# Kernel tuning notes

Hardware: AMD Instinct MI355X
Metric: run time of the kernel (lower is better)

Reference implementation:

```python
"""Hybrid decoder trunk: 4 layers of an interleaved + parallel hybrid with Hymba-style meta tokens.

Even layers: RG-LRU (Griffin) and chunked gated linear attention (GLA) run as parallel head
groups behind one combined input projection and one output projection. Odd layers: multi-head
latent attention (DeepSeek-V3 MLA) with a decoupled rotary key. Every branch is gated
Mamba-block style by a SiLU path of its own width. Pre-RMSNorm, plain residual adds, final RMSNorm.

Inputs : x (BATCH, SEQ, D_MODEL) float32, positions (BATCH, SEQ) int32, learned parameters.
Output : (BATCH, SEQ, D_MODEL); the 16 prepended meta tokens are dropped.
"""
import jax, jax.numpy as jnp
from jax import lax
import numpy as np

D_MODEL = 1024
BATCH = 8
SEQ = 2048
DEPTH = 4

N_META = 16
EPS = 1e-6
RNN_WIDTH = D_MODEL
RNN_BLOCKS = 8
RNN_BLOCK = RNN_WIDTH // RNN_BLOCKS
CONV_WIDTH = 4
RGLRU_C = 8.0
GLA_HEADS = 4
GLA_DK = D_MODEL // 2 // GLA_HEADS
GLA_DV = D_MODEL // GLA_HEADS
GLA_GATE_RANK = 16
GLA_TAU = 16.0
GLA_CHUNK = 64
MLA_HEADS = 16
MLA_NOPE = 64
MLA_ROPE = 32
MLA_V = 64
MLA_Q_RANK = D_MODEL // 2
MLA_KV_RANK = D_MODEL // 4
ROPE_BASE = 10000.0
Q_BLOCK = 128

N_AB = (DEPTH + 1) // 2
N_C = DEPTH // 2

EVEN_SPLITS = (RNN_WIDTH, RNN_WIDTH, GLA_HEADS * GLA_DK, GLA_HEADS * GLA_DK,
               GLA_HEADS * GLA_DV, GLA_GATE_RANK, GLA_HEADS * GLA_DV)
EVEN_IN = sum(EVEN_SPLITS)
EVEN_MIX = RNN_WIDTH + GLA_HEADS * GLA_DV
ODD_SPLITS = (MLA_Q_RANK, MLA_KV_RANK, MLA_ROPE, MLA_HEADS * MLA_V)
ODD_IN = sum(ODD_SPLITS)
ODD_MIX = MLA_HEADS * MLA_V


def _split(t, sizes):
    idx = np.cumsum(sizes)[:-1].tolist()
    return jnp.split(t, idx, axis=-1)


def rmsnorm(x, g):
    xf = x.astype(jnp.float32)
    y = xf * lax.rsqrt(jnp.mean(xf * xf, axis=-1, keepdims=True) + EPS)
    return (y * g.astype(jnp.float32)).astype(x.dtype)


def apply_rope(x, cos, sin):
    xf = x.astype(jnp.float32)
    x1, x2 = jnp.split(xf, 2, axis=-1)
    return jnp.concatenate([x1 * cos - x2 * sin, x2 * cos + x1 * sin], axis=-1).astype(x.dtype)


def causal_conv(x, w, b):
    T = x.shape[1]
    xp = jnp.pad(x, ((0, 0), (CONV_WIDTH - 1, 0), (0, 0)))
    y = xp[:, 0:T] * w[0]
    for k in range(1, CONV_WIDTH):
        y = y + xp[:, k:k + T] * w[k]
    return y + b


def rglru(x, gate_a_w, gate_a_b, gate_x_w, gate_x_b, lam):
    B, T, _ = x.shape
    xf = x.astype(jnp.float32)
    xb = xf.reshape(B, T, RNN_BLOCKS, RNN_BLOCK)
    r = jax.nn.sigmoid(jnp.einsum('btgi,gij->btgj', xb, gate_a_w.astype(jnp.float32)).reshape(B, T, RNN_WIDTH)
                       + gate_a_b.astype(jnp.float32))
    i = jax.nn.sigmoid(jnp.einsum('btgi,gij->btgj', xb, gate_x_w.astype(jnp.float32)).reshape(B, T, RNN_WIDTH)
                       + gate_x_b.astype(jnp.float32))
    log_a = -RGLRU_C * r * jax.nn.softplus(-lam.astype(jnp.float32))
    a = jnp.exp(log_a)
    u = jnp.sqrt(-jnp.expm1(2.0 * log_a)) * (i * xf)

    def combine(e1, e2):
        a1, b1 = e1
        a2, b2 = e2
        return a1 * a2, a2 * b1 + b2

    _, h = lax.associative_scan(combine, (a, u), axis=1)
    return h.astype(x.dtype)


def gla_chunked(q, k, v, log_alpha):
    B, T, H, DK = q.shape
    DV = v.shape[-1]
    dtype = v.dtype
    pad = (-N_META) % GLA_CHUNK
    padf = lambda t: jnp.pad(t.astype(jnp.float32), ((0, 0), (pad, 0), (0, 0), (0, 0)))
    q, k, v, la = padf(q), padf(k), padf(v), padf(log_alpha)
    Tp = T + pad
    N = Tp // GLA_CHUNK

    def chunks(t):
        return t.reshape(B, N, GLA_CHUNK, H, t.shape[-1]).transpose(1, 0, 3, 2, 4)

    q, k, v, la = chunks(q), chunks(k), chunks(v), chunks(la)
    b = jnp.cumsum(la, axis=3)
    b_last = b[:, :, :, -1:, :]
    q_dec = q * jnp.exp(b)
    k_inv = k * jnp.exp(-b)
    k_end = k * jnp.exp(b_last - b)
    causal = jnp.tril(jnp.ones((GLA_CHUNK, GLA_CHUNK), dtype=bool))
    s = jnp.where(causal, jnp.einsum('nbhcd,nbhsd->nbhcs', q_dec, k_inv), 0.0)
    o_intra = jnp.einsum('nbhcs,nbhse->nbhce', s, v)

    def step(S, inp):
        qd, ke, vv, bl = inp
        o = jnp.einsum('bhcd,bhde->bhce', qd, S)
        S = jnp.exp(bl)[:, :, 0, :, None] * S + jnp.einsum('bhcd,bhce->bhde', ke, vv)
        return S, o

    S0 = jnp.zeros((B, H, DK, DV), jnp.float32)
    _, o_inter = lax.scan(step, S0, (q_dec, k_end, v, b_last))
    o = (o_intra + o_inter).transpose(1, 0, 3, 2, 4).reshape(B, Tp, H, DV)[:, pad:]
    return o.astype(dtype)


def ab_mixer(h, w_in, conv_w, conv_b, gate_a_w, gate_a_b, gate_x_w, gate_x_b, lam,
             alpha_w, alpha_b, gla_norm, w_out):
    B, T, _ = h.shape
    xa, ga, q, k, v, ad, gb = _split(h @ w_in, EVEN_SPLITS)
    ya = rglru(causal_conv(xa, conv_w, conv_b), gate_a_w, gate_a_b, gate_x_w, gate_x_b, lam)
    ya = ya * jax.nn.silu(ga)
    q = q.reshape(B, T, GLA_HEADS, GLA_DK) * (GLA_DK ** -0.5)
    k = k.reshape(B, T, GLA_HEADS, GLA_DK)
    v = v.reshape(B, T, GLA_HEADS, GLA_DV)
    log_alpha = jax.nn.log_sigmoid((ad @ alpha_w + alpha_b).astype(jnp.float32)) / GLA_TAU
    log_alpha = log_alpha.reshape(B, T, GLA_HEADS, GLA_DK)
    ob = rmsnorm(gla_chunked(q, k, v, log_alpha), gla_norm).reshape(B, T, GLA_HEADS * GLA_DV)
    ob = ob * jax.nn.silu(gb)
    return jnp.concatenate([ya, ob], axis=-1) @ w_out


def causal_mla_attention(q_nope, q_rope, k_nope, k_rope, v):
    T = q_nope.shape[1]
    Tp = -(-T // Q_BLOCK) * Q_BLOCK
    padt = lambda t: jnp.pad(t, ((0, 0), (0, Tp - T)) + ((0, 0),) * (t.ndim - 2))
    q_nope, q_rope, k_nope, k_rope, v = map(padt, (q_nope, q_rope, k_nope, k_rope, v))
    scale = (MLA_NOPE + MLA_ROPE) ** -0.5
    outs = []
    for n in range(Tp // Q_BLOCK):
        q0, q1 = n * Q_BLOCK, (n + 1) * Q_BLOCK
        s = (jnp.einsum('bqhd,bkhd->bhqk', q_nope[:, q0:q1], k_nope[:, :q1])
             + jnp.einsum('bqhr,bkr->bhqk', q_rope[:, q0:q1], k_rope[:, :q1]))
        s = s.astype(jnp.float32) * scale
        qi = jnp.arange(q0, q1)[:, None]
        ki = jnp.arange(q1)[None, :]
        s = jnp.where(ki <= qi, s, -jnp.inf)
        p = jax.nn.softmax(s, axis=-1).astype(v.dtype)
        outs.append(jnp.einsum('bhqk,bkhd->bqhd', p, v[:, :q1]))
    return jnp.concatenate(outs, axis=1)[:, :T]


def mla_mixer(h, w_in, q_norm, w_q_up, kv_norm, w_kv_up, w_out, cos, sin):
    B, T, _ = h.shape
    cq, ckv, k_rope, gate = _split(h @ w_in, ODD_SPLITS)
    q = (rmsnorm(cq, q_norm) @ w_q_up).reshape(B, T, MLA_HEADS, MLA_NOPE + MLA_ROPE)
    q_nope, q_rope = q[..., :MLA_NOPE], q[..., MLA_NOPE:]
    kv = (rmsnorm(ckv, kv_norm) @ w_kv_up).reshape(B, T, MLA_HEADS, MLA_NOPE + MLA_V)
    k_nope, v = kv[..., :MLA_NOPE], kv[..., MLA_NOPE:]
    q_rope = apply_rope(q_rope, cos[:, :, None, :], sin[:, :, None, :])
    k_rope = apply_rope(k_rope, cos, sin)
    o = causal_mla_attention(q_nope, q_rope, k_nope, k_rope, v).reshape(B, T, ODD_MIX)
    return (o * jax.nn.silu(gate)) @ w_out


def setup_inputs(seed: int = 0) -> dict:
    key = jax.random.key(seed)
    ks = iter(jax.random.split(key, 32))
    nrm = lambda shape, scale: jax.random.normal(next(ks), shape, jnp.float32) * scale
    u = jax.random.uniform(next(ks), (N_AB, RNN_WIDTH), jnp.float32, 0.9, 0.999)
    s = u ** (1.0 / RGLRU_C)
    lam = jnp.log(s) - jnp.log1p(-s)
    return {
        "x": nrm((BATCH, SEQ, D_MODEL), 1.0),
        "positions": jnp.broadcast_to(jnp.arange(SEQ, dtype=jnp.int32)[None], (BATCH, SEQ)),
        "meta_tokens": nrm((N_META, D_MODEL), 1.0),
        "ab_norm": 1.0 + nrm((N_AB, D_MODEL), 0.1),
        "ab_w_in": nrm((N_AB, D_MODEL, EVEN_IN), D_MODEL ** -0.5),
        "ab_conv_w": nrm((N_AB, CONV_WIDTH, RNN_WIDTH), CONV_WIDTH ** -0.5),
        "ab_conv_b": nrm((N_AB, RNN_WIDTH), 0.01),
        "ab_gate_a_w": nrm((N_AB, RNN_BLOCKS, RNN_BLOCK, RNN_BLOCK), RNN_BLOCK ** -0.5),
        "ab_gate_a_b": nrm((N_AB, RNN_WIDTH), 0.01),
        "ab_gate_x_w": nrm((N_AB, RNN_BLOCKS, RNN_BLOCK, RNN_BLOCK), RNN_BLOCK ** -0.5),
        "ab_gate_x_b": nrm((N_AB, RNN_WIDTH), 0.01),
        "ab_lru_lambda": lam,
        "ab_alpha_w": nrm((N_AB, GLA_GATE_RANK, GLA_HEADS * GLA_DK), GLA_GATE_RANK ** -0.5),
        "ab_alpha_b": nrm((N_AB, GLA_HEADS * GLA_DK), 0.1),
        "ab_gla_norm": 1.0 + nrm((N_AB, GLA_DV), 0.1),
        "ab_w_out": nrm((N_AB, EVEN_MIX, D_MODEL), EVEN_MIX ** -0.5),
        "c_norm": 1.0 + nrm((N_C, D_MODEL), 0.1),
        "c_w_in": nrm((N_C, D_MODEL, ODD_IN), D_MODEL ** -0.5),
        "c_q_norm": 1.0 + nrm((N_C, MLA_Q_RANK), 0.1),
        "c_w_q_up": nrm((N_C, MLA_Q_RANK, MLA_HEADS * (MLA_NOPE + MLA_ROPE)), MLA_Q_RANK ** -0.5),
        "c_kv_norm": 1.0 + nrm((N_C, MLA_KV_RANK), 0.1),
        "c_w_kv_up": nrm((N_C, MLA_KV_RANK, MLA_HEADS * (MLA_NOPE + MLA_V)), MLA_KV_RANK ** -0.5),
        "c_w_out": nrm((N_C, ODD_MIX, D_MODEL), ODD_MIX ** -0.5),
        "final_norm": 1.0 + nrm((D_MODEL,), 0.1),
    }


def reference(x, positions, meta_tokens, ab_norm, ab_w_in, ab_conv_w, ab_conv_b, ab_gate_a_w,
              ab_gate_a_b, ab_gate_x_w, ab_gate_x_b, ab_lru_lambda, ab_alpha_w, ab_alpha_b,
              ab_gla_norm, ab_w_out, c_norm, c_w_in, c_q_norm, c_w_q_up, c_kv_norm, c_w_kv_up,
              c_w_out, final_norm):
    B = x.shape[0]
    meta = jnp.broadcast_to(meta_tokens.astype(x.dtype)[None], (B, N_META, D_MODEL))
    h = jnp.concatenate([meta, x], axis=1)
    meta_pos = jnp.broadcast_to(jnp.arange(N_META, dtype=positions.dtype)[None], (B, N_META))
    pos = jnp.concatenate([meta_pos, positions + N_META], axis=1)
    inv_freq = ROPE_BASE ** (-jnp.arange(0, MLA_ROPE, 2, dtype=jnp.float32) / MLA_ROPE)
    ang = pos.astype(jnp.float32)[..., None] * inv_freq
    cos, sin = jnp.cos(ang), jnp.sin(ang)
    for layer in range(DEPTH):
        j = layer // 2
        if layer % 2 == 0:
            h = h + ab_mixer(rmsnorm(h, ab_norm[j]), ab_w_in[j], ab_conv_w[j], ab_conv_b[j],
                             ab_gate_a_w[j], ab_gate_a_b[j], ab_gate_x_w[j], ab_gate_x_b[j],
                             ab_lru_lambda[j], ab_alpha_w[j], ab_alpha_b[j], ab_gla_norm[j],
                             ab_w_out[j])
        else:
            h = h + mla_mixer(rmsnorm(h, c_norm[j]), c_w_in[j], c_q_norm[j], c_w_q_up[j],
                              c_kv_norm[j], c_w_kv_up[j], c_w_out[j], cos, sin)
    h = rmsnorm(h, final_norm)
    return h[:, N_META:]
```

## Files before the change

### kernel.hip

```cpp
#include <hip/hip_runtime.h>
#include <hip/hip_cooperative_groups.h>
#include <cstdio>
#include <cmath>
namespace cg = cooperative_groups;

typedef unsigned short bf16_t;
typedef short bf16x8 __attribute__((ext_vector_type(8)));
typedef float f32x4 __attribute__((ext_vector_type(4)));
typedef unsigned u32x4 __attribute__((ext_vector_type(4)));
typedef unsigned u32x2 __attribute__((ext_vector_type(2)));

constexpr int T_ = 2064;
constexpr int M_ = 8 * T_;
constexpr int TP_ = 2112;
constexpr float EPS_ = 1e-6f;
constexpr int SMEM_BYTES = 75776;
constexpr float QSCALE_MLA = 0.10206207261596575f * 1.4426950408889634f;

constexpr size_t W_PER_J = 11796480;
constexpr size_t W_IN_E = 0, W_OUT_E = 5373952, W_IN_O = 7471104, W_Q = 9437184, W_KV = 10223616, W_O = 10747904;

struct Params {
  const float* x; const int* positions; const float* meta;
  const float *ab_norm, *ab_w_in, *ab_conv_w, *ab_conv_b, *ab_gate_a_w, *ab_gate_a_b, *ab_gate_x_w, *ab_gate_x_b,
// ... 45 lines not shown
  w.W = (bf16_t*)opaque_ptr((unsigned char*)p.out);
  return w;
}

__device__ __forceinline__ unsigned cvt_pk_bf16(float lo, float hi) {
  unsigned r; asm("v_cvt_pk_bf16_f32 %0, %1, %2" : "=v"(r) : "v"(lo), "v"(hi)); return r;
}
__device__ __forceinline__ float bf2f(bf16_t v) { return __uint_as_float(((unsigned)v) << 16); }
__device__ __forceinline__ float bflo(unsigned v) { return __uint_as_float(v << 16); }
__device__ __forceinline__ float bfhi(unsigned v) { return __uint_as_float(v & 0xffff0000u); }
__device__ __forceinline__ bf16_t f2bf(float f) { return (bf16_t)(cvt_pk_bf16(f, 0.f) & 0xffffu); }
__device__ __forceinline__ float sigmoidf_(float x) { return 1.f / (1.f + __expf(-x)); }
__device__ __forceinline__ float siluf_(float x) { return x / (1.f + __expf(-x)); }
__device__ __forceinline__ bf16x8 as_bf16x8(u32x4 v) { return __builtin_bit_cast(bf16x8, v); }
__device__ __forceinline__ int opaque_tid() { int t = threadIdx.x; asm volatile("" : "+v"(t)); return t; }
__device__ __forceinline__ int opaque_bid() { int t = blockIdx.x; asm volatile("" : "+s"(t)); return t; }
#define MFMA16(a, b, c) __builtin_amdgcn_mfma_f32_16x16x32_bf16((a), (b), (c), 0, 0, 0)

__shared__ __attribute__((aligned(16))) unsigned char smem[SMEM_BYTES + 16];

#define XB_TMO      128
#define XB_XCNT(j)  (256  + 64 * (j))
#define XB_XSUB(j)  (1280 + 64 * (j))
#define XB_XGEN(j)  (2304 + 64 * (j))
#define XB_TOP      3328
#define XB_TOPGEN   3392
#define XCD_BAR_WORDS 3456
#define XB_SPIN_CAP (1u << 18)
#define LAS __attribute__((address_space(3)))
constexpr size_t BAR_OFF = 260046848;
// ... 235 lines not shown
#pragma unroll
    for (int ni = 0; ni < 4; ++ni)
#pragma unroll
      for (int ti = 0; ti < 4; ++ti) {
        const size_t off = (size_t)(tokw + ti * 16) * 1024 + nw + ni * 16 + 4 * lq;
        const u32x2 hi = *(const u32x2*)(ws.HHI + off), lo = *(const u32x2*)(ws.HLO + off);
        const float h0 = bflo(hi.x) + bflo(lo.x) + acc[ni][ti][0], h1 = bfhi(hi.x) + bfhi(lo.x) + acc[ni][ti][1];
        const float h2 = bflo(hi.y) + bflo(lo.y) + acc[ni][ti][2], h3 = bfhi(hi.y) + bfhi(lo.y) + acc[ni][ti][3];
        u32x2 nh; nh.x = cvt_pk_bf16(h0, h1); nh.y = cvt_pk_bf16(h2, h3);
        u32x2 nl; nl.x = cvt_pk_bf16(h0 - bflo(nh.x), h1 - bfhi(nh.x)); nl.y = cvt_pk_bf16(h2 - bflo(nh.y), h3 - bfhi(nh.y));
        if (!dry) { *(u32x2*)(ws.HHI + off) = nh; *(u32x2*)(ws.HLO + off) = nl; }
      }
  }
}

template <bool RS, int EPI>
__device__ __forceinline__ void gemm_stream(const WS& ws, const bf16_t* A0, const bf16_t* A1, int lda, int ktsplit, int kstride,
                                            const bf16_t* __restrict__ W, int K, float invK, int ntn, int ntiles, int bid, bool dry) {
  bf16_t* As = (bf16_t*)smem;
  bf16_t* Bs = As + 2 * 128 * 72;
  float* rsl = (float*)(smem + 73728);
  const int tid = opaque_tid(), lane = tid & 63, w = tid >> 6, wm = w >> 1, wn = w & 1, lr = lane & 15, lq = lane >> 4;
  const int G = gridDim.x;
  const int nk = K >> 6;
  if (bid >= ntiles) return;
  const int my_tiles = (ntiles - 1 - bid) / G + 1;
  const int S = my_tiles * nk;
  f32x4 acc[4][4];
#pragma unroll
  for (int a = 0; a < 4; ++a)
#pragma unroll
    for (int b = 0; b < 4; ++b) acc[a][b] = (f32x4){0.f, 0.f, 0.f, 0.f};
  u32x4 ra0[4], rb0[4], ra1[4], rb1[4];
  float ss[4] = {0.f, 0.f, 0.f, 0.f};
  int l_id = bid, l_kt = 0, st_kt = 0, c_id = bid, c_kt = 0;

  auto issue = [&](u32x4 (&ra)[4], u32x4 (&rb)[4]) {
    const int mt = l_id / ntn, nt = l_id - mt * ntn;
    const bf16_t* A = (l_kt < ktsplit) ? A0 : A1;
    const int kk = (l_kt < ktsplit) ? l_kt : l_kt - ktsplit;
    const bf16_t* ap = A + (size_t)(mt * 128 + (tid >> 3)) * lda + kk * kstride + (tid & 7) * 8;
    const bf16_t* wp = W + (size_t)(nt * 128 + (tid >> 3)) * K + l_kt * 64 + (tid & 7) * 8;
#pragma unroll
    for (int i = 0; i < 4; ++i) {
      ra[i] = *(const u32x4*)(ap + (size_t)i * 32 * lda);
      rb[i] = *(const u32x4*)(wp + (size_t)i * 32 * K);
    }
    if (++l_kt == nk) { l_kt = 0; l_id += G; }
  };
  auto store = [&](const u32x4 (&ra)[4], const u32x4 (&rb)[4], int buf) {
    bf16_t* Ab = As + buf * 128 * 72;
    bf16_t* Bb = Bs + buf * 128 * 72;
#pragma unroll
    for (int i = 0; i < 4; ++i) {
      if (RS) {
        float s = 0.f, v;
        v = bflo(ra[i].x); s += v * v; v = bfhi(ra[i].x); s += v * v;
        v = bflo(ra[i].y); s += v * v; v = bfhi(ra[i].y); s += v * v;
        v = bflo(ra[i].z); s += v * v; v = bfhi(ra[i].z); s += v * v;
        v = bflo(ra[i].w); s += v * v; v = bfhi(ra[i].w); s += v * v;
        ss[i] += s;
      }
      *(u32x4*)(Ab + ((tid >> 3) + 32 * i) * 72 + (tid & 7) * 8) = ra[i];
      *(u32x4*)(Bb + ((tid >> 3) + 32 * i) * 72 + (tid & 7) * 8) = rb[i];
    }
    if (RS) {
      if (++st_kt == nk) {
        st_kt = 0;
#pragma unroll
        for (int i = 0; i < 4; ++i) {
          float s = ss[i];
          s += __shfl_xor(s, 1); s += __shfl_xor(s, 2); s += __shfl_xor(s, 4);
          if ((tid & 7) == 0) rsl[(tid >> 3) + 32 * i] = rsqrtf(s * invK + EPS_);
          ss[i] = 0.f;
        }
      }
    }
  };
  auto compute = [&](int buf) {
    const bf16_t* Ab = As + buf * 128 * 72 + (wn * 64 + lr) * 72 + lq * 8;
    const bf16_t* Bb = Bs + buf * 128 * 72 + (wm * 64 + lr) * 72 + lq * 8;
#pragma unroll
    for (int ks = 0; ks < 2; ++ks) {
      bf16x8 wf[4], xf[4];
#pragma unroll
      for (int i = 0; i < 4; ++i) {
        wf[i] = *(const bf16x8*)(Bb + i * 16 * 72 + ks * 32);
        xf[i] = *(const bf16x8*)(Ab + i * 16 * 72 + ks * 32);
      }
#pragma unroll
      for (int ni = 0; ni < 4; ++ni)
#pragma unroll
        for (int ti = 0; ti < 4; ++ti) acc[ni][ti] = MFMA16(wf[ni], xf[ti], acc[ni][ti]);
    }
  };
  auto tile_end = [&]() {
    float rs[4] = {1.f, 1.f, 1.f, 1.f};
    if (RS) {
#pragma unroll
      for (int ti = 0; ti < 4; ++ti) rs[ti] = rsl[wn * 64 + ti * 16 + lr];
    }
    const int mt = c_id / ntn, nt = c_id - mt * ntn;
    gemm_epilogue<EPI>(ws, acc, rs, mt * 128, nt * 128, wm, wn, lr, lq, dry);
#pragma unroll
    for (int a = 0; a < 4; ++a)
#pragma unroll
      for (int b = 0; b < 4; ++b) acc[a][b] = (f32x4){0.f, 0.f, 0.f, 0.f};
    c_id += G;
  };

  issue(ra0, rb0);
  issue(ra1, rb1);
  store(ra0, rb0, 0);
  __syncthreads();
#pragma unroll 1
  for (int s = 0; s < S; s += 2) {
    if (s + 2 < S) issue(ra0, rb0);
    compute(0);
    store(ra1, rb1, 1);
    __syncthreads();
    if (s + 3 < S) issue(ra1, rb1);
    compute(1);
    c_kt += 2;
    if (c_kt == nk) { c_kt = 0; tile_end(); }
    if (s + 2 < S) store(ra0, rb0, 0);
    __syncthreads();
  }
}


__device__ __forceinline__ void gla_decay_unit(const Params& p, const WS& ws, int j, int u) {
  const int c = u % 33; const int bh = u / 33; const int hd = bh & 3, b = bh >> 2;
  bf16_t* Qs = (bf16_t*)smem;
  bf16_t* Ks = Qs + 64 * 136;
  float* ADs = (float*)(smem + 2 * 64 * 136 * 2);
  float* HT = ADs + 64 * 16;
  const int tid = opaque_tid();
  const int tbase = 64 * c - 48;
#pragma unroll
  for (int i = 0; i < 4; ++i) {
    const int ci = tid + 256 * i; const int row = ci >> 4, ch = ci & 15; const int t = tbase + row;
    u32x4 qv = (u32x4){0, 0, 0, 0}, kv = (u32x4){0, 0, 0, 0};
    if (t >= 0) {
      qv = *(const u32x4*)(ws.Q + (size_t)(b * T_ + t) * 512 + hd * 128 + ch * 8);
// ... 87 lines not shown
    }
    ebl[0] = BLp[c * 128 + 16 * (2 * w) + lr];
    ebl[1] = BLp[c * 128 + 16 * (2 * w + 1) + lr];
  };
  prefetch(0);
#pragma unroll 1
  for (int c = 0; c < 33; ++c) {
#pragma unroll
    for (int i = 0; i < 4; ++i) {
      const int ci = tid + 256 * i; const int row = ci >> 4, ch = ci & 15;
      *(u32x4*)(QDs + row * 136 + ch * 8) = qr[i];
      *(u32x4*)(KIs + row * 136 + ch * 8) = kr[i];
      const unsigned kk[4] = {kr[i].x, kr[i].y, kr[i].z, kr[i].w};
#pragma unroll
      for (int e = 0; e < 4; ++e) {
        KIT[(ch * 8 + 2 * e) * 72 + row] = (bf16_t)(kk[e] & 0xffffu);
        KIT[(ch * 8 + 2 * e + 1) * 72 + row] = (bf16_t)(kk[e] >> 16);
      }
    }
    {
      const int row = tid >> 2, ch = tid & 3;
      const unsigned vv[4] = {vr.x, vr.y, vr.z, vr.w};
#pragma unroll
      for (int e = 0; e < 4; ++e) {
        VTs[(ch * 8 + 2 * e) * 72 + row] = (bf16_t)(vv[e] & 0xffffu);
        VTs[(ch * 8 + 2 * e + 1) * 72 + row] = (bf16_t)(vv[e] >> 16);
      }
    }
    const float eb0 = ebl[0], eb1 = ebl[1];
    __syncthreads();
    if (c + 1 < 33) prefetch(c + 1);
    bf16x8 xq[4];
#pragma unroll
    for (int ks = 0; ks < 4; ++ks) xq[ks] = *(const bf16x8*)(QDs + (16 * w + lr) * 136 + 32 * ks + 8 * lq);
    const int irow = 16 * w + lr;
#pragma unroll
    for (int mt = 0; mt < 4; ++mt) {
      u32x2 pk = (u32x2){0u, 0u};
      if (mt <= w) {
        f32x4 a = (f32x4){0.f, 0.f, 0.f, 0.f};
#pragma unroll
// ... 5 lines not shown
        const float v0 = (ip + 0 <= irow) ? a[0] : 0.f, v1 = (ip + 1 <= irow) ? a[1] : 0.f;
        const float v2 = (ip + 2 <= irow) ? a[2] : 0.f, v3 = (ip + 3 <= irow) ? a[3] : 0.f;
        pk.x = cvt_pk_bf16(v0, v1); pk.y = cvt_pk_bf16(v2, v3);
      }
      *(u32x2*)(Ps + irow * 72 + 16 * mt + 4 * lq) = pk;
    }
    __syncthreads();
    f32x4 oacc[2];
    oacc[0] = (f32x4){0.f, 0.f, 0.f, 0.f}; oacc[1] = (f32x4){0.f, 0.f, 0.f, 0.f};
#pragma unroll
    for (int ks = 0; ks < 2; ++ks) {
      if (2 * ks <= w) {
        const bf16x8 pb = *(const bf16x8*)(Ps + irow * 72 + 32 * ks + 8 * lq);
#pragma unroll
        for (int mt = 0; mt < 2; ++mt) {
          const bf16x8 vf = *(const bf16x8*)(VTs + (16 * mt + lr) * 72 + 32 * ks + 8 * lq);
          oacc[mt] = MFMA16(vf, pb, oacc[mt]);
        }
      }
    }
#pragma unroll
    for (int ks = 0; ks < 4; ++ks)
#pragma unroll
      for (int mt = 0; mt < 2; ++mt) {
        const bf16x8 sf = *(const bf16x8*)(STs + (16 * mt + lr) * 136 + 32 * ks + 8 * lq);
        oacc[mt] = MFMA16(sf, xq[ks], oacc[mt]);
      }
    {
      const int t = 64 * c - 48 + irow;
      float sq = 0.f;
#pragma unroll
// ... 2 lines not shown
      if (t >= 0 && !dry) {
        const size_t row = (size_t)(b * T_ + t);
#pragma unroll
        for (int mt = 0; mt < 2; ++mt) {
          u32x2 pk; pk.x = cvt_pk_bf16(oacc[mt][0], oacc[mt][1]); pk.y = cvt_pk_bf16(oacc[mt][2], oacc[mt][3]);
          *(u32x2*)(ws.V + row * 1024 + hd * 256 + sl * 32 + 16 * mt + 4 * lq) = pk;
        }
        if (lq == 0) ws.SSQ[row * 32 + hd * 8 + sl] = sq;
      }
    }
    __syncthreads();
#pragma unroll
    for (int ntl = 0; ntl < 2; ++ntl) {
#pragma unroll
      for (int ks = 0; ks < 2; ++ks) {
        const bf16x8 kf = *(const bf16x8*)(KIT + (16 * (2 * w + ntl) + lr) * 72 + 32 * ks + 8 * lq);
#pragma unroll
        for (int mt = 0; mt < 2; ++mt) {
          const bf16x8 vf = *(const bf16x8*)(VTs + (16 * mt + lr) * 72 + 32 * ks + 8 * lq);
          sacc[mt][ntl] = MFMA16(vf, kf, sacc[mt][ntl]);
        }
      }
      const float e = ntl ? eb1 : eb0;
#pragma unroll
      for (int mt = 0; mt < 2; ++mt) {
        sacc[mt][ntl] = sacc[mt][ntl] * e;
#pragma unroll
        for (int jj = 0; jj < 4; ++jj) STs[(16 * mt + 4 * lq + jj) * 136 + 16 * (2 * w + ntl) + lr] = f2bf(sacc[mt][ntl][jj]);
      }
    }
    __syncthreads();
  }
}

__device__ __forceinline__ void rglru_unit(const Params& p, const WS& ws, int j, int u, bool dry = false) {
  const int jq = u & 3, g = (u >> 2) & 7, b = u >> 5;
  bf16_t* XC = (bf16_t*)smem;
  bf16_t* WG = XC + 64 * 136;
  float* AUa = (float*)(smem + 34816);
  float* AUu = AUa + 64 * 32;
  float* SEGA = AUu + 64 * 32;
  float* SEGH = SEGA + 256;
  float* CARRY = SEGH + 256;
  const int tid = opaque_tid(), lane = tid & 63, w = tid >> 6, lr = lane & 15, lq = lane >> 4;
#pragma unroll 4
  for (int i = 0; i < 32; ++i) {
    const int e = tid + 256 * i;
    const int gate = e >> 12, k = (e >> 5) & 127, n = e & 31;
    const float* gw = gate ? p.ab_gate_x_w : p.ab_gate_a_w;
    WG[(gate * 32 + n) * 136 + k] = f2bf(gw[((size_t)(j * 8 + g) * 128 + k) * 128 + 32 * jq + n]);
  }
  if (tid < 32) CARRY[tid] = 0.f;
  const int cc = tid & 15, rb = 4 * (tid >> 4);
  float cw[4][8], cb[8];
#pragma unroll
  for (int e = 0; e < 8; ++e) {
// ... 71 lines not shown
            ga_[gate][mt] = MFMA16(wf, xf, ga_[gate][mt]);
          }
      }
      const int tok = 16 * w + lr;
#pragma unroll
      for (int mt = 0; mt < 2; ++mt)
#pragma unroll
        for (int jj = 0; jj < 4; ++jj) {
          const int n = 16 * mt + 4 * lq + jj;
          const float xcv = bf2f(XC[tok * 136 + 32 * jq + n]);
          const float r = sigmoidf_(ga_[0][mt][jj] + ba[mt][jj]);
          const float ig = sigmoidf_(ga_[1][mt][jj] + bx[mt][jj]);
          const float la = -r * sp[mt][jj];
          const float a = __expf(la);
          const float mult = sqrtf(fmaxf(-expm1f(2.f * la), 0.f));
          AUa[tok * 32 + n] = a;
          AUu[tok * 32 + n] = mult * ig * xcv;
        }
    }
    __syncthreads();
    {
      float A = 1.f, Hh = 0.f;
#pragma unroll
      for (int i = 0; i < 8; ++i) {
        const float a = AUa[(8 * ssg + i) * 32 + sc], uu = AUu[(8 * ssg + i) * 32 + sc];
        Hh = a * Hh + uu; A *= a;
      }
      SEGA[ssg * 32 + sc] = A; SEGH[ssg * 32 + sc] = Hh;
    }
    __syncthreads();
    float hin = CARRY[sc];
#pragma unroll
    for (int s2 = 0; s2 < 7; ++s2)
      if (s2 < ssg) hin = SEGA[s2 * 32 + sc] * hin + SEGH[s2 * 32 + sc];
    __syncthreads();
    {
      float h = hin;
#pragma unroll
      for (int i = 0; i < 8; ++i) {
        const float a = AUa[(8 * ssg + i) * 32 + sc], uu = AUu[(8 * ssg + i) * 32 + sc];
        h = a * h + uu;
        const int t = t0 + 8 * ssg + i;
        if (t < T_ && !dry) ws.GA[(size_t)(b * T_ + t) * 1024 + 128 * g + 32 * jq + sc] = f2bf(h * siluf_(gcur[i]));
      }
      if (ssg == 7) CARRY[sc] = h;
    }
  }
  __syncthreads();
}

__device__ __forceinline__ void phase_gla_norm(const Params& p, const WS& ws, int j) {
  const size_t gtid = (size_t)opaque_bid() * 256 + opaque_tid(), gsz = (size_t)gridDim.x * 256;
  const float* gn = p.ab_gla_norm + j * 256;
  for (size_t idx = gtid; idx < (size_t)M_ * 128; idx += gsz) {
    const size_t row = idx >> 7; const int c8 = (int)(idx & 127); const int hd = c8 >> 5; const int dv = (c8 & 31) * 8;
// ... 208 lines not shown
  const XcdBarrier xb = xcd_barrier_post((unsigned*)(p.ws + BAR_OFF), xst);
  {
    const WS ws = make_ws(p);
    phase_prologue(p, ws);
  }
  xcd_barrier(xb);
#pragma unroll 1
  for (int layer = 0; layer < 4; ++layer) {
    const int j = layer >> 1;
    if ((layer & 1) == 0) {
      {
        const WS ws = make_ws(p);
        const bf16_t* wb = ws.W + (size_t)j * W_PER_J;
#pragma unroll 1
        for (int rep = 0; rep < REP_GEMM; ++rep)
          gemm_stream<true, EPI_E1>(ws, ws.HHI, nullptr, 1024, 1 << 30, 64, wb + W_IN_E, 1024, 1.f / 1024.f, 41, 129 * 41, opaque_bid(), false);
      }
      xcd_barrier(xb);
      {
        const WS ws = make_ws(p);
#pragma unroll 1
        for (int u = opaque_bid(); u < 8 * 4 * 33; u += gridDim.x) gla_decay_unit(p, ws, j, u);
      }
      xcd_barrier(xb);
      {
#pragma unroll 1
        for (int rep = 0; rep < REP_E2; ++rep)
#pragma unroll 1
        for (int u = opaque_bid(); u < 512; u += gridDim.x) {
          if (u & 1) { const WS ws = make_ws(p); rglru_unit(p, ws, j, u >> 1, rep < REP_E2 - 1); }
          else { const WS ws = make_ws(p); gla_unit(p, ws, u >> 1, rep < REP_E2 - 1); }
        }
      }
      xcd_barrier(xb);
      {
        const WS ws = make_ws(p);
        phase_gla_norm(p, ws, j);
      }
      xcd_barrier(xb);
      {
        const WS ws = make_ws(p);
        const bf16_t* wb = ws.W + (size_t)j * W_PER_J;
#pragma unroll 1
        for (int rep = 0; rep < REP_GEMM; ++rep)
          gemm_stream<false, EPI_RES>(ws, ws.GA, ws.V, 1024, 16, 64, wb + W_OUT_E, 2048, 0.f, 8, 129 * 8, opaque_bid(), rep < REP_GEMM - 1);
      }
      xcd_barrier(xb);
    } else {
      {
        const WS ws = make_ws(p);
        const bf16_t* wb = ws.W + (size_t)j * W_PER_J;
#pragma unroll 1
        for (int rep = 0; rep < REP_GEMM; ++rep)
          gemm_stream<true, EPI_O1>(ws, ws.HHI, nullptr, 1024, 1 << 30, 64, wb + W_IN_O, 1024, 1.f / 1024.f, 15, 129 * 15, opaque_bid(), false);
      }
      xcd_barrier(xb);
      {
        const WS ws = make_ws(p);
        const bf16_t* wb = ws.W + (size_t)j * W_PER_J;
#pragma unroll 1
        for (int rep = 0; rep < REP_GEMM; ++rep) {
          gemm_stream<true, EPI_Q>(ws, ws.CQ, nullptr, 512, 1 << 30, 64, wb + W_Q, 512, 1.f / 512.f, 12, 129 * 12, opaque_bid(), false);
          gemm_stream<true, EPI_KV>(ws, ws.CKV, nullptr, 256, 1 << 30, 64, wb + W_KV, 256, 1.f / 256.f, 16, 129 * 16, (opaque_bid() + (int)(gridDim.x >> 1)) % (int)gridDim.x, false);
        }
      }
      xcd_barrier(xb);
      {
        const WS ws = make_ws(p);
#pragma unroll 1
        for (int rep = 0; rep < REP_ATTN; ++rep)
#pragma unroll 1
        for (int u = opaque_bid(); u < 17 * 128; u += gridDim.x) { attn_unit(ws, u, rep < REP_ATTN - 1); __syncthreads(); }
      }
      xcd_barrier(xb);
      {
        const WS ws = make_ws(p);
        const bf16_t* wb = ws.W + (size_t)j * W_PER_J;
#pragma unroll 1
        for (int rep = 0; rep < REP_GEMM; ++rep)
          gemm_stream<false, EPI_RES>(ws, ws.QB, nullptr, 1536, 1 << 30, 96, wb + W_O, 1024, 0.f, 8, 129 * 8, opaque_bid(), rep < REP_GEMM - 1);
      }
      xcd_barrier(xb);
    }
  }
  {
    const WS ws = make_ws(p);
    phase_final(p, ws);
  }
}

extern "C" void kernel_launch(void* const* d_in, const int* in_sizes, int n_in, void* d_out, int out_size, void* d_ws,
                              size_t ws_size, hipStream_t stream) {
  static int grid_blocks = 0;
  if (!grid_blocks) {
    int dev = 0, cus = 0, per_cu = 0;
// ... 25 lines not shown
```

Baseline: 3.021 ms.

## Swizzle GEMM LDS tiles, remap tiles per XCD, pad scan buffers, serpentine attention

The GEMM staging buffers now use an XOR-swizzled, unpadded 128-byte row layout instead of 72-element padded rows. Tiles are grouped into 8-row M panels, and block IDs are remapped so each XCD works on contiguous tiles, which should improve L2 reuse. Clamping the issue index removes the tail branches in the pipeline. The change also swizzles the GLA transposed K/V LDS writes, pads the RG-LRU scan arrays to stride 33 to avoid bank conflicts, and assigns attention units in a serpentine order to balance load. A new global_load_lds GEMM variant is added but not called. The risks are that the xcd_bid mapping assumes the grid is divisible by 8, and that the swizzle indexing could be wrong.

```diff
diff --git a/kernel.hip b/kernel.hip
--- a/kernel.hip
+++ b/kernel.hip
@@ -83,6 +83,7 @@
 __device__ __forceinline__ float siluf_(float x) { return x / (1.f + __expf(-x)); }
 __device__ __forceinline__ bf16x8 as_bf16x8(u32x4 v) { return __builtin_bit_cast(bf16x8, v); }
 __device__ __forceinline__ int opaque_tid() { int t = threadIdx.x; asm volatile("" : "+v"(t)); return t; }
+__device__ __forceinline__ int xcd_bid(int bid) { const int gpx = gridDim.x >> 3; return (bid & 7) * gpx + (bid >> 3); }
 __device__ __forceinline__ int opaque_bid() { int t = blockIdx.x; asm volatile("" : "+s"(t)); return t; }
 #define MFMA16(a, b, c) __builtin_amdgcn_mfma_f32_16x16x32_bf16((a), (b), (c), 0, 0, 0)
 
@@ -348,120 +349,219 @@
   }
 }
 
+__device__ __forceinline__ float sumsq8(bf16x8 v) {
+  const u32x4 u = __builtin_bit_cast(u32x4, v);
+  float s = 0.f, t;
+  t = bflo(u.x); s += t * t; t = bfhi(u.x); s += t * t; t = bflo(u.y); s += t * t; t = bfhi(u.y); s += t * t;
+  t = bflo(u.z); s += t * t; t = bfhi(u.z); s += t * t; t = bflo(u.w); s += t * t; t = bfhi(u.w); s += t * t;
+  return s;
+}
+__device__ __forceinline__ void tile_of(int pos, int ntn, int& mt, int& nt) {
+  const int full = 128 * ntn;
+  if (pos < full) { const int panel = pos / (8 * ntn); const int rem = pos - panel * 8 * ntn; nt = rem >> 3; mt = panel * 8 + (rem & 7); }
+  else { mt = 128; nt = pos - full; }
+}
 template <bool RS, int EPI>
 __device__ __forceinline__ void gemm_stream(const WS& ws, const bf16_t* A0, const bf16_t* A1, int lda, int ktsplit, int kstride,
                                             const bf16_t* __restrict__ W, int K, float invK, int ntn, int ntiles, int bid, bool dry) {
-  bf16_t* As = (bf16_t*)smem;
-  bf16_t* Bs = As + 2 * 128 * 72;
-  float* rsl = (float*)(smem + 73728);
+  unsigned char* As = smem;
+  unsigned char* Bs = smem + 32768;
   const int tid = opaque_tid(), lane = tid & 63, w = tid >> 6, wm = w >> 1, wn = w & 1, lr = lane & 15, lq = lane >> 4;
   const int G = gridDim.x;
   const int nk = K >> 6;
-  if (bid >= ntiles) return;
-  const int my_tiles = (ntiles - 1 - bid) / G + 1;
-  const int S = my_tiles * nk;
-  f32x4 acc[4][4];
-#pragma unroll
-  for (int a = 0; a < 4; ++a)
-#pragma unroll
-    for (int b = 0; b < 4; ++b) acc[a][b] = (f32x4){0.f, 0.f, 0.f, 0.f};
-  u32x4 ra0[4], rb0[4], ra1[4], rb1[4];
-  float ss[4] = {0.f, 0.f, 0.f, 0.f};
-  int l_id = bid, l_kt = 0, st_kt = 0, c_id = bid, c_kt = 0;
-
-  auto issue = [&](u32x4 (&ra)[4], u32x4 (&rb)[4]) {
-    const int mt = l_id / ntn, nt = l_id - mt * ntn;
-    const bf16_t* A = (l_kt < ktsplit) ? A0 : A1;
-    const int kk = (l_kt < ktsplit) ? l_kt : l_kt - ktsplit;
-    const bf16_t* ap = A + (size_t)(mt * 128 + (tid >> 3)) * lda + kk * kstride + (tid & 7) * 8;
-    const bf16_t* wp = W + (size_t)(nt * 128 + (tid >> 3)) * K + l_kt * 64 + (tid & 7) * 8;
-#pragma unroll
-    for (int i = 0; i < 4; ++i) {
-      ra[i] = *(const u32x4*)(ap + (size_t)i * 32 * lda);
-      rb[i] = *(const u32x4*)(wp + (size_t)i * 32 * K);
-    }
-    if (++l_kt == nk) { l_kt = 0; l_id += G; }
-  };
-  auto store = [&](const u32x4 (&ra)[4], const u32x4 (&rb)[4], int buf) {
-    bf16_t* Ab = As + buf * 128 * 72;
-    bf16_t* Bb = Bs + buf * 128 * 72;
-#pragma unroll
-    for (int i = 0; i < 4; ++i) {
+  if (bid < ntiles) {
+    const int my_tiles = (ntiles - 1 - bid) / G + 1;
+    const int last_id = bid + (my_tiles - 1) * G;
+    const int S = my_tiles * nk;
+    f32x4 acc[4][4];
+#pragma unroll
+    for (int a = 0; a < 4; ++a)
+#pragma unroll
+      for (int b = 0; b < 4; ++b) acc[a][b] = (f32x4){0.f, 0.f, 0.f, 0.f};
+    u32x4 ra0[4], rb0[4], ra1[4], rb1[4];
+    float ss[4] = {0.f, 0.f, 0.f, 0.f};
+    int l_id = bid, l_kt = 0, c_id = bid, c_kt = 0, st_kt = 0;
+    float* rsl = (float*)(smem + 65536);
+    const int srow = tid >> 3;
+    const int soff = srow * 128 + (((tid & 7) ^ (srow & 7)) << 4);
+
+    auto issue = [&](u32x4 (&ra)[4], u32x4 (&rb)[4]) {
+      const int idc = l_id < last_id ? l_id : last_id;
+      int mt, nt; tile_of(idc, ntn, mt, nt);
+      const bf16_t* A = (l_kt < ktsplit) ? A0 : A1;
+      const int kk = (l_kt < ktsplit) ? l_kt : l_kt - ktsplit;
+      const bf16_t* ap = A + (size_t)(mt * 128 + srow) * lda + kk * kstride + (tid & 7) * 8;
+      const bf16_t* wp = W + (size_t)(nt * 128 + srow) * K + l_kt * 64 + (tid & 7) * 8;
+#pragma unroll
+      for (int i = 0; i < 4; ++i) {
+        ra[i] = *(const u32x4*)(ap + (size_t)i * 32 * lda);
+        rb[i] = *(const u32x4*)(wp + (size_t)i * 32 * K);
+      }
+      if (++l_kt == nk) { l_kt = 0; l_id += G; }
+    };
+    auto store = [&](const u32x4 (&ra)[4], const u32x4 (&rb)[4], int buf) {
+#pragma unroll
+      for (int i = 0; i < 4; ++i) {
+        if (RS) ss[i] += sumsq8(__builtin_bit_cast(bf16x8, ra[i]));
+        *(u32x4*)(As + buf * 16384 + i * 4096 + soff) = ra[i];
+        *(u32x4*)(Bs + buf * 16384 + i * 4096 + soff) = rb[i];
+      }
       if (RS) {
-        float s = 0.f, v;
-        v = bflo(ra[i].x); s += v * v; v = bfhi(ra[i].x); s += v * v;
-        v = bflo(ra[i].y); s += v * v; v = bfhi(ra[i].y); s += v * v;
-        v = bflo(ra[i].z); s += v * v; v = bfhi(ra[i].z); s += v * v;
-        v = bflo(ra[i].w); s += v * v; v = bfhi(ra[i].w); s += v * v;
-        ss[i] += s;
-      }
-      *(u32x4*)(Ab + ((tid >> 3) + 32 * i) * 72 + (tid & 7) * 8) = ra[i];
-      *(u32x4*)(Bb + ((tid >> 3) + 32 * i) * 72 + (tid & 7) * 8) = rb[i];
-    }
-    if (RS) {
-      if (++st_kt == nk) {
-        st_kt = 0;
+        if (++st_kt == nk) {
+          st_kt = 0;
+#pragma unroll
+          for (int i = 0; i < 4; ++i) {
+            float t = ss[i];
+            t += __shfl_xor(t, 1); t += __shfl_xor(t, 2); t += __shfl_xor(t, 4);
+            if ((tid & 7) == 0) rsl[srow + 32 * i] = rsqrtf(t * invK + EPS_);
+            ss[i] = 0.f;
+          }
+        }
+      }
+    };
+    auto compute = [&](int buf) {
+      const unsigned char* Ab = As + buf * 16384 + (wn * 64 + lr) * 128;
+      const unsigned char* Bb = Bs + buf * 16384 + (wm * 64 + lr) * 128;
+#pragma unroll
+      for (int ks = 0; ks < 2; ++ks) {
+        const int sw = ((ks * 4 + lq) ^ (lr & 7)) << 4;
+        bf16x8 wf[4], xf[4];
 #pragma unroll
         for (int i = 0; i < 4; ++i) {
-          float s = ss[i];
-          s += __shfl_xor(s, 1); s += __shfl_xor(s, 2); s += __shfl_xor(s, 4);
-          if ((tid & 7) == 0) rsl[(tid >> 3) + 32 * i] = rsqrtf(s * invK + EPS_);
-          ss[i] = 0.f;
-        }
-      }
-    }
-  };
-  auto compute = [&](int buf) {
-    const bf16_t* Ab = As + buf * 128 * 72 + (wn * 64 + lr) * 72 + lq * 8;
-    const bf16_t* Bb = Bs + buf * 128 * 72 + (wm * 64 + lr) * 72 + lq * 8;
-#pragma unroll
-    for (int ks = 0; ks < 2; ++ks) {
-      bf16x8 wf[4], xf[4];
+          wf[i] = *(const bf16x8*)(Bb + i * 2048 + sw);
+          xf[i] = *(const bf16x8*)(Ab + i * 2048 + sw);
+        }
+#pragma unroll
+        for (int ni = 0; ni < 4; ++ni)
+#pragma unroll
+          for (int ti = 0; ti < 4; ++ti) acc[ni][ti] = MFMA16(wf[ni], xf[ti], acc[ni][ti]);
+      }
+    };
+    auto tile_end = [&]() {
+      float rs[4] = {1.f, 1.f, 1.f, 1.f};
+      if (RS) {
+#pragma unroll
+        for (int ti = 0; ti < 4; ++ti) rs[ti] = rsl[wn * 64 + ti * 16 + lr];
+      }
+      int mt, nt; tile_of(c_id, ntn, mt, nt);
+      gemm_epilogue<EPI>(ws, acc, rs, mt * 128, nt * 128, wm, wn, lr, lq, dry);
+#pragma unroll
+      for (int a = 0; a < 4; ++a)
+#pragma unroll
+        for (int b = 0; b < 4; ++b) acc[a][b] = (f32x4){0.f, 0.f, 0.f, 0.f};
+      c_id += G;
+    };
+
+    issue(ra0, rb0);
+    issue(ra1, rb1);
+    store(ra0, rb0, 0);
+    __syncthreads();
+#pragma unroll 1
+    for (int s = 0; s < S; s += 2) {
+      issue(ra0, rb0);
+      compute(0);
+      store(ra1, rb1, 1);
+      __syncthreads();
+      issue(ra1, rb1);
+      compute(1);
+      c_kt += 2;
+      if (c_kt == nk) { c_kt = 0; tile_end(); }
+      store(ra0, rb0, 0);
+      __syncthreads();
+    }
+  }
+  __syncthreads();
+}
+
+template <bool RS, int EPI>
+__device__ __forceinline__ void gemm_glds(const WS& ws, const bf16_t* A0, const bf16_t* A1, int lda, int ktsplit, int kstride,
+                                          const bf16_t* __restrict__ W, int K, float invK, int ntn, int ntiles, int bid, bool dry) {
+  unsigned char* As = smem;
+  unsigned char* Bs = smem + 32768;
+  const int tid = opaque_tid(), lane = tid & 63, w = tid >> 6, wm = w >> 1, wn = w & 1, lr = lane & 15, lq = lane >> 4;
+  const int G = gridDim.x;
+  const int nk = K >> 6;
+  if (bid < ntiles) {
+    const int my_tiles = (ntiles - 1 - bid) / G + 1;
+    const int S = my_tiles * nk;
+    f32x4 acc[4][4];
+#pragma unroll
+    for (int a = 0; a < 4; ++a)
+#pragma unroll
+      for (int b = 0; b < 4; ++b) acc[a][b] = (f32x4){0.f, 0.f, 0.f, 0.f};
+    float ss[4] = {0.f, 0.f, 0.f, 0.f};
+    int l_id = bid, l_kt = 0, c_id = bid, c_kt = 0;
+    const int lrow = lane >> 3;
+    const int lc = (lane & 7) ^ lrow;
+    auto issue = [&](int buf) {
+      int mt, nt; tile_of(l_id, ntn, mt, nt);
+      const bf16_t* A = (l_kt < ktsplit) ? A0 : A1;
+      const int kk = (l_kt < ktsplit) ? l_kt : l_kt - ktsplit;
+      const bf16_t* ap = A + (size_t)(mt * 128 + w * 32 + lrow) * lda + kk * kstride + lc * 8;
+      const bf16_t* wp = W + (size_t)(nt * 128 + w * 32 + lrow) * K + l_kt * 64 + lc * 8;
+      unsigned char* la = As + buf * 16384 + w * 4096 + lane * 16;
+      unsigned char* lb = Bs + buf * 16384 + w * 4096 + lane * 16;
 #pragma unroll
       for (int i = 0; i < 4; ++i) {
-        wf[i] = *(const bf16x8*)(Bb + i * 16 * 72 + ks * 32);
-        xf[i] = *(const bf16x8*)(Ab + i * 16 * 72 + ks * 32);
-      }
-#pragma unroll
-      for (int ni = 0; ni < 4; ++ni)
-#pragma unroll
-        for (int ti = 0; ti < 4; ++ti) acc[ni][ti] = MFMA16(wf[ni], xf[ti], acc[ni][ti]);
-    }
-  };
-  auto tile_end = [&]() {
-    float rs[4] = {1.f, 1.f, 1.f, 1.f};
-    if (RS) {
-#pragma unroll
-      for (int ti = 0; ti < 4; ++ti) rs[ti] = rsl[wn * 64 + ti * 16 + lr];
-    }
-    const int mt = c_id / ntn, nt = c_id - mt * ntn;
-    gemm_epilogue<EPI>(ws, acc, rs, mt * 128, nt * 128, wm, wn, lr, lq, dry);
-#pragma unroll
-    for (int a = 0; a < 4; ++a)
-#pragma unroll
-      for (int b = 0; b < 4; ++b) acc[a][b] = (f32x4){0.f, 0.f, 0.f, 0.f};
-    c_id += G;
-  };
-
-  issue(ra0, rb0);
-  issue(ra1, rb1);
-  store(ra0, rb0, 0);
+        __builtin_amdgcn_global_load_lds((const unsigned*)(ap + (size_t)i * 8 * lda), (unsigned*)(la + i * 1024), 16, 0, 0);
+        __builtin_amdgcn_global_load_lds((const unsigned*)(wp + (size_t)i * 8 * K), (unsigned*)(lb + i * 1024), 16, 0, 0);
+      }
+      if (++l_kt == nk) { l_kt = 0; l_id += G; }
+    };
+    auto compute = [&](int buf) {
+      const unsigned char* Ab = As + buf * 16384 + (wn * 64 + lr) * 128;
+      const unsigned char* Bb = Bs + buf * 16384 + (wm * 64 + lr) * 128;
+#pragma unroll
+      for (int ks = 0; ks < 2; ++ks) {
+        const int sw = ((ks * 4 + lq) ^ (lr & 7)) << 4;
+        bf16x8 wf[4], xf[4];
+#pragma unroll
+        for (int i = 0; i < 4; ++i) {
+          wf[i] = *(const bf16x8*)(Bb + i * 2048 + sw);
+          xf[i] = *(const bf16x8*)(Ab + i * 2048 + sw);
+        }
+        if (RS) {
+#pragma unroll
+          for (int i = 0; i < 4; ++i) ss[i] += sumsq8(xf[i]);
+        }
+#pragma unroll
+        for (int ni = 0; ni < 4; ++ni)
+#pragma unroll
+          for (int ti = 0; ti < 4; ++ti) acc[ni][ti] = MFMA16(wf[ni], xf[ti], acc[ni][ti]);
+      }
+    };
+    auto tile_end = [&]() {
+      float rs[4] = {1.f, 1.f, 1.f, 1.f};
+      if (RS) {
+#pragma unroll
+        for (int ti = 0; ti < 4; ++ti) {
+          float t = ss[ti];
+          t += __shfl_xor(t, 16); t += __shfl_xor(t, 32);
+          rs[ti] = rsqrtf(t * invK + EPS_);
+          ss[ti] = 0.f;
+        }
+      }
+      int mt, nt; tile_of(c_id, ntn, mt, nt);
+      gemm_epilogue<EPI>(ws, acc, rs, mt * 128, nt * 128, wm, wn, lr, lq, dry);
+#pragma unroll
+      for (int a = 0; a < 4; ++a)
+#pragma unroll
+        for (int b = 0; b < 4; ++b) acc[a][b] = (f32x4){0.f, 0.f, 0.f, 0.f};
+      c_id += G;
+    };
+    issue(0);
+#pragma unroll 1
+    for (int s = 0; s < S; ++s) {
+      asm volatile("s_waitcnt vmcnt(0)" ::: "memory");
+      __builtin_amdgcn_s_barrier();
+      asm volatile("" ::: "memory");
+      if (s + 1 < S) issue((s + 1) & 1);
+      compute(s & 1);
+      if (++c_kt == nk) { c_kt = 0; tile_end(); }
+    }
+  }
   __syncthreads();
-#pragma unroll 1
-  for (int s = 0; s < S; s += 2) {
-    if (s + 2 < S) issue(ra0, rb0);
-    compute(0);
-    store(ra1, rb1, 1);
-    __syncthreads();
-    if (s + 3 < S) issue(ra1, rb1);
-    compute(1);
-    c_kt += 2;
-    if (c_kt == nk) { c_kt = 0; tile_end(); }
-    if (s + 2 < S) store(ra0, rb0, 0);
-    __syncthreads();
-  }
-}
-
+}
 
 __device__ __forceinline__ void gla_decay_unit(const Params& p, const WS& ws, int j, int u) {
   const int c = u % 33; const int bh = u / 33; const int hd = bh & 3, b = bh >> 2;
@@ -579,8 +679,8 @@
       const unsigned kk[4] = {kr[i].x, kr[i].y, kr[i].z, kr[i].w};
 #pragma unroll
       for (int e = 0; e < 4; ++e) {
-        KIT[(ch * 8 + 2 * e) * 72 + row] = (bf16_t)(kk[e] & 0xffffu);
-        KIT[(ch * 8 + 2 * e + 1) * 72 + row] = (bf16_t)(kk[e] >> 16);
+        KIT[(ch * 8 + 2 * e) * 72 + (row ^ ((ch & 7) << 3))] = (bf16_t)(kk[e] & 0xffffu);
+        KIT[(ch * 8 + 2 * e + 1) * 72 + (row ^ ((ch & 7) << 3))] = (bf16_t)(kk[e] >> 16);
       }
     }
     {
@@ -588,8 +688,8 @@
       const unsigned vv[4] = {vr.x, vr.y, vr.z, vr.w};
 #pragma unroll
       for (int e = 0; e < 4; ++e) {
-        VTs[(ch * 8 + 2 * e) * 72 + row] = (bf16_t)(vv[e] & 0xffffu);
-        VTs[(ch * 8 + 2 * e + 1) * 72 + row] = (bf16_t)(vv[e] >> 16);
+        VTs[(ch * 8 + 2 * e) * 72 + (row ^ (ch << 3))] = (bf16_t)(vv[e] & 0xffffu);
+        VTs[(ch * 8 + 2 * e + 1) * 72 + (row ^ (ch << 3))] = (bf16_t)(vv[e] >> 16);
       }
     }
     const float eb0 = ebl[0], eb1 = ebl[1];
@@ -625,7 +725,7 @@
         const bf16x8 pb = *(const bf16x8*)(Ps + irow * 72 + 32 * ks + 8 * lq);
 #pragma unroll
         for (int mt = 0; mt < 2; ++mt) {
-          const bf16x8 vf = *(const bf16x8*)(VTs + (16 * mt + lr) * 72 + 32 * ks + 8 * lq);
+          const bf16x8 vf = *(const bf16x8*)(VTs + (16 * mt + lr) * 72 + (((4 * ks + lq) ^ (((16 * mt + lr) >> 3) & 3)) << 3));
           oacc[mt] = MFMA16(vf, pb, oacc[mt]);
         }
       }
@@ -658,10 +758,10 @@
     for (int ntl = 0; ntl < 2; ++ntl) {
 #pragma unroll
       for (int ks = 0; ks < 2; ++ks) {
-        const bf16x8 kf = *(const bf16x8*)(KIT + (16 * (2 * w + ntl) + lr) * 72 + 32 * ks + 8 * lq);
+        const bf16x8 kf = *(const bf16x8*)(KIT + (16 * (2 * w + ntl) + lr) * 72 + (((4 * ks + lq) ^ (((16 * (2 * w + ntl) + lr) >> 3) & 7)) << 3));
 #pragma unroll
         for (int mt = 0; mt < 2; ++mt) {
-          const bf16x8 vf = *(const bf16x8*)(VTs + (16 * mt + lr) * 72 + 32 * ks + 8 * lq);
+          const bf16x8 vf = *(const bf16x8*)(VTs + (16 * mt + lr) * 72 + (((4 * ks + lq) ^ (((16 * mt + lr) >> 3) & 3)) << 3));
           sacc[mt][ntl] = MFMA16(vf, kf, sacc[mt][ntl]);
         }
       }
@@ -682,8 +782,8 @@
   bf16_t* XC = (bf16_t*)smem;
   bf16_t* WG = XC + 64 * 136;
   float* AUa = (float*)(smem + 34816);
-  float* AUu = AUa + 64 * 32;
-  float* SEGA = AUu + 64 * 32;
+  float* AUu = AUa + 64 * 33;
+  float* SEGA = AUu + 64 * 33;
   float* SEGH = SEGA + 256;
   float* CARRY = SEGH + 256;
   const int tid = opaque_tid(), lane = tid & 63, w = tid >> 6, lr = lane & 15, lq = lane >> 4;
@@ -785,8 +885,8 @@
           const float la = -r * sp[mt][jj];
           const float a = __expf(la);
           const float mult = sqrtf(fmaxf(-expm1f(2.f * la), 0.f));
-          AUa[tok * 32 + n] = a;
-          AUu[tok * 32 + n] = mult * ig * xcv;
+          AUa[tok * 33 + n] = a;
+          AUu[tok * 33 + n] = mult * ig * xcv;
         }
     }
     __syncthreads();
@@ -794,7 +894,7 @@
       float A = 1.f, Hh = 0.f;
 #pragma unroll
       for (int i = 0; i < 8; ++i) {
-        const float a = AUa[(8 * ssg + i) * 32 + sc], uu = AUu[(8 * ssg + i) * 32 + sc];
+        const float a = AUa[(8 * ssg + i) * 33 + sc], uu = AUu[(8 * ssg + i) * 33 + sc];
         Hh = a * Hh + uu; A *= a;
       }
       SEGA[ssg * 32 + sc] = A; SEGH[ssg * 32 + sc] = Hh;
@@ -809,7 +909,7 @@
       float h = hin;
 #pragma unroll
       for (int i = 0; i < 8; ++i) {
-        const float a = AUa[(8 * ssg + i) * 32 + sc], uu = AUu[(8 * ssg + i) * 32 + sc];
+        const float a = AUa[(8 * ssg + i) * 33 + sc], uu = AUu[(8 * ssg + i) * 33 + sc];
         h = a * h + uu;
         const int t = t0 + 8 * ssg + i;
         if (t < T_ && !dry) ws.GA[(size_t)(b * T_ + t) * 1024 + 128 * g + 32 * jq + sc] = f2bf(h * siluf_(gcur[i]));
@@ -1048,7 +1148,7 @@
         const bf16_t* wb = ws.W + (size_t)j * W_PER_J;
 #pragma unroll 1
         for (int rep = 0; rep < REP_GEMM; ++rep)
-          gemm_stream<true, EPI_E1>(ws, ws.HHI, nullptr, 1024, 1 << 30, 64, wb + W_IN_E, 1024, 1.f / 1024.f, 41, 129 * 41, opaque_bid(), false);
+          gemm_stream<true, EPI_E1>(ws, ws.HHI, nullptr, 1024, 1 << 30, 64, wb + W_IN_E, 1024, 1.f / 1024.f, 41, 129 * 41, xcd_bid(opaque_bid()), false);
       }
       xcd_barrier(xb);
       {
@@ -1077,7 +1177,7 @@
         const bf16_t* wb = ws.W + (size_t)j * W_PER_J;
 #pragma unroll 1
         for (int rep = 0; rep < REP_GEMM; ++rep)
-          gemm_stream<false, EPI_RES>(ws, ws.GA, ws.V, 1024, 16, 64, wb + W_OUT_E, 2048, 0.f, 8, 129 * 8, opaque_bid(), rep < REP_GEMM - 1);
+          gemm_stream<false, EPI_RES>(ws, ws.GA, ws.V, 1024, 16, 64, wb + W_OUT_E, 2048, 0.f, 8, 129 * 8, xcd_bid(opaque_bid()), rep < REP_GEMM - 1);
       }
       xcd_barrier(xb);
     } else {
@@ -1086,7 +1186,7 @@
         const bf16_t* wb = ws.W + (size_t)j * W_PER_J;
 #pragma unroll 1
         for (int rep = 0; rep < REP_GEMM; ++rep)
-          gemm_stream<true, EPI_O1>(ws, ws.HHI, nullptr, 1024, 1 << 30, 64, wb + W_IN_O, 1024, 1.f / 1024.f, 15, 129 * 15, opaque_bid(), false);
+          gemm_stream<true, EPI_O1>(ws, ws.HHI, nullptr, 1024, 1 << 30, 64, wb + W_IN_O, 1024, 1.f / 1024.f, 15, 129 * 15, xcd_bid(opaque_bid()), false);
       }
       xcd_barrier(xb);
       {
@@ -1094,8 +1194,8 @@
         const bf16_t* wb = ws.W + (size_t)j * W_PER_J;
 #pragma unroll 1
         for (int rep = 0; rep < REP_GEMM; ++rep) {
-          gemm_stream<true, EPI_Q>(ws, ws.CQ, nullptr, 512, 1 << 30, 64, wb + W_Q, 512, 1.f / 512.f, 12, 129 * 12, opaque_bid(), false);
-          gemm_stream<true, EPI_KV>(ws, ws.CKV, nullptr, 256, 1 << 30, 64, wb + W_KV, 256, 1.f / 256.f, 16, 129 * 16, (opaque_bid() + (int)(gridDim.x >> 1)) % (int)gridDim.x, false);
+          gemm_stream<true, EPI_Q>(ws, ws.CQ, nullptr, 512, 1 << 30, 64, wb + W_Q, 512, 1.f / 512.f, 12, 129 * 12, xcd_bid(opaque_bid()), false);
+          gemm_stream<true, EPI_KV>(ws, ws.CKV, nullptr, 256, 1 << 30, 64, wb + W_KV, 256, 1.f / 256.f, 16, 129 * 16, xcd_bid((opaque_bid() + (int)(gridDim.x >> 1)) % (int)gridDim.x), false);
         }
       }
       xcd_barrier(xb);
@@ -1104,7 +1204,11 @@
 #pragma unroll 1
         for (int rep = 0; rep < REP_ATTN; ++rep)
 #pragma unroll 1
-        for (int u = opaque_bid(); u < 17 * 128; u += gridDim.x) { attn_unit(ws, u, rep < REP_ATTN - 1); __syncthreads(); }
+        for (int r = 0, b0 = opaque_bid(); r * (int)gridDim.x < 17 * 128; ++r) {
+          const int u = r * (int)gridDim.x + ((r & 1) ? (int)gridDim.x - 1 - b0 : b0);
+          if (u < 17 * 128) attn_unit(ws, u, rep < REP_ATTN - 1);
+          __syncthreads();
+        }
       }
       xcd_barrier(xb);
       {
@@ -1112,7 +1216,7 @@
         const bf16_t* wb = ws.W + (size_t)j * W_PER_J;
 #pragma unroll 1
         for (int rep = 0; rep < REP_GEMM; ++rep)
-          gemm_stream<false, EPI_RES>(ws, ws.QB, nullptr, 1536, 1 << 30, 96, wb + W_O, 1024, 0.f, 8, 129 * 8, opaque_bid(), rep < REP_GEMM - 1);
+          gemm_stream<false, EPI_RES>(ws, ws.QB, nullptr, 1536, 1 << 30, 96, wb + W_O, 1024, 0.f, 8, 129 * 8, xcd_bid(opaque_bid()), rep < REP_GEMM - 1);
       }
       xcd_barrier(xb);
     }
```

New measurement: 2.765 ms. 8.5% less time.
